# Performance work log

Measured on AMD Instinct MI355X. Metric: run time of the kernel, lower is better.

The kernel has to match this reference:

```python
import jax
import jax.numpy as jnp
from jax import lax


D_MODEL = 2048
BATCH = 1
SEQ = 8192
DEPTH = 2

CTX_LEN = 256
GRID_W = 64
Q_BLOCK = 128
ROPE_BASE = 10000.0
EPS = 1e-6
N_BRANCH = 4
BRANCH_W = 1024
CONV_W = 1024
CONV_K = 3
GQA_HEADS = 8
GQA_KV_HEADS = 2
GQA_GROUP = GQA_HEADS // GQA_KV_HEADS
GQA_HEAD_DIM = 128
GQA_KV_W = GQA_KV_HEADS * GQA_HEAD_DIM
MLA_HEADS = 8
MLA_Q_RANK = 512
MLA_KV_RANK = 512
MLA_NOPE = 128
MLA_ROPE = 64
MLA_V = 128
SGU_W = 1024
SGU_GROUPS = 8
SGU_CHUNK = 128
D_FF = 4 * D_MODEL

KV_COLS = 2 * GQA_KV_W + MLA_KV_RANK + MLA_ROPE
Q_COLS = GQA_HEADS * GQA_HEAD_DIM + MLA_Q_RANK
A_COLS = 3 * CONV_W
D_COLS = 2 * SGU_W
G_COLS = N_BRANCH * D_MODEL
IN_COLS = KV_COLS + Q_COLS + A_COLS + D_COLS + G_COLS
IN_SPLITS = (KV_COLS, KV_COLS + Q_COLS, KV_COLS + Q_COLS + A_COLS, KV_COLS + Q_COLS + A_COLS + D_COLS)
KV_SPLITS = (GQA_KV_W, 2 * GQA_KV_W, 2 * GQA_KV_W + MLA_KV_RANK)
Q_SPLITS = (GQA_HEADS * GQA_HEAD_DIM,)


def rms_norm(x, g):
    xf = x.astype(jnp.float32)
    y = xf * lax.rsqrt(jnp.mean(xf * xf, axis=-1, keepdims=True) + EPS)
    return (y * g.astype(jnp.float32)).astype(x.dtype)


def layer_norm(x, g, b):
    xf = x.astype(jnp.float32)
    mu = jnp.mean(xf, axis=-1, keepdims=True)
    xc = xf - mu
    y = xc * lax.rsqrt(jnp.mean(xc * xc, axis=-1, keepdims=True) + EPS)
    return (y * g.astype(jnp.float32) + b.astype(jnp.float32)).astype(x.dtype)


def modulate(x, g, shift, scale):
    return rms_norm(x, g) * (1 + scale) + shift


def adaln(cond, w, b):
    m = jax.nn.silu(cond) @ w + b
    if m.ndim == 2:
        m = m[:, None, :]
    return jnp.split(m, 6, axis=-1)


def axial_angles(n_tok, rot_dim):
    n_rows = n_tok // GRID_W
    row = jnp.repeat(jnp.arange(n_rows), GRID_W).astype(jnp.float32)
    col = jnp.tile(jnp.arange(GRID_W), n_rows).astype(jnp.float32)
    axis_dim = rot_dim // 2
    inv = ROPE_BASE ** (-jnp.arange(0, axis_dim, 2, dtype=jnp.float32) / axis_dim)
    return row[:, None] * inv, col[:, None] * inv


def rope_axis(x, ang):
    cos = jnp.cos(ang)[None, :, None, :].astype(x.dtype)
    sin = jnp.sin(ang)[None, :, None, :].astype(x.dtype)
    x1, x2 = jnp.split(x, 2, axis=-1)
    return jnp.concatenate([x1 * cos - x2 * sin, x1 * sin + x2 * cos], axis=-1)


def axial_rope(x, ang_row, ang_col):
    x_row, x_col = jnp.split(x, 2, axis=-1)
    return jnp.concatenate([rope_axis(x_row, ang_row), rope_axis(x_col, ang_col)], axis=-1)


def block_attention(q, k, v):
    B, S = q.shape[0], q.shape[1]
    n_blk = S // Q_BLOCK
    scale = q.shape[-1] ** -0.5
    qb = q.reshape((B, n_blk, Q_BLOCK) + q.shape[2:]).swapaxes(0, 1)

    def one_block(q_blk):
        s = jnp.einsum('bqhgd,bthd->bhgqt', q_blk, k).astype(jnp.float32) * scale
        p = jax.nn.softmax(s, axis=-1).astype(v.dtype)
        return jnp.einsum('bhgqt,bthe->bqhge', p, v)

    out = lax.map(one_block, qb)
    return out.swapaxes(0, 1).reshape((B, S) + out.shape[3:])


def short_conv(x, w):
    S = x.shape[1]
    pad = CONV_K // 2
    xp = jnp.pad(x, ((0, 0), (pad, pad), (0, 0)))
    out = xp[:, 0:S] * w[0]
    for tap in range(1, CONV_K):
        out = out + xp[:, tap:tap + S] * w[tap]
    return out


def spatial_gating(u, v, ln_g, ln_b, w_s, b_s):
    B, S, _ = v.shape
    n_chunk = S // SGU_CHUNK
    v = layer_norm(v, ln_g, ln_b)
    vc = v.reshape(B, n_chunk, SGU_CHUNK, SGU_GROUPS, SGU_W // SGU_GROUPS)
    mixed = jnp.einsum('gpq,bnqgc->bnpgc', w_s, vc) + b_s.T[:, :, None]
    return u * mixed.reshape(B, S, SGU_W)


def attn_kv(p_kv, lp, rope_b, rope_c):
    B, S, _ = p_kv.shape
    k_b, v_b, c_kv, k_r = jnp.split(p_kv, KV_SPLITS, axis=-1)
    k_b = rms_norm(k_b.reshape(B, S, GQA_KV_HEADS, GQA_HEAD_DIM), lp['k_norm_g'])
    v_b = v_b.reshape(B, S, GQA_KV_HEADS, GQA_HEAD_DIM)
    c_kv = rms_norm(c_kv, lp['mla_kv_norm_g'])
    kv = (c_kv @ lp['w_ukv']).reshape(B, S, MLA_HEADS, MLA_NOPE + MLA_V)
    k_nope, v_c = jnp.split(kv, (MLA_NOPE,), axis=-1)
    k_r = k_r[:, :, None, :]
    if rope_b is not None:
        k_b = axial_rope(k_b, *rope_b)
        k_r = axial_rope(k_r, *rope_c)
    k_c = jnp.concatenate([k_nope, jnp.broadcast_to(k_r, (B, S, MLA_HEADS, MLA_ROPE))], axis=-1)
    return k_b, v_b, k_c, v_c


def attn_q(p_q, lp, rope_b, rope_c):
    B, S, _ = p_q.shape
    q_b, c_q = jnp.split(p_q, Q_SPLITS, axis=-1)
    q_b = rms_norm(q_b.reshape(B, S, GQA_HEADS, GQA_HEAD_DIM), lp['q_norm_g'])
    c_q = rms_norm(c_q, lp['mla_q_norm_g'])
    q_c = (c_q @ lp['w_uq']).reshape(B, S, MLA_HEADS, MLA_NOPE + MLA_ROPE)
    q_nope, q_rope = jnp.split(q_c, (MLA_NOPE,), axis=-1)
    if rope_b is not None:
        q_b = axial_rope(q_b, *rope_b)
        q_rope = axial_rope(q_rope, *rope_c)
    q_b = q_b.reshape(B, S, GQA_KV_HEADS, GQA_GROUP, GQA_HEAD_DIM)
    q_c = jnp.concatenate([q_nope, q_rope], axis=-1)[:, :, :, None, :]
    return q_b, q_c


def token_mixer(h, lp, rope_b, rope_c, ctx_kv):
    B, S, _ = h.shape
    p = h @ lp['w_in']
    p_kv, p_q, p_a, p_d, p_g = jnp.split(p, IN_SPLITS, axis=-1)
    kv_self = attn_kv(p_kv, lp, rope_b, rope_c)
    if ctx_kv is None:
        k_b, v_b, k_c, v_c = kv_self
    else:
        k_b, v_b, k_c, v_c = [jnp.concatenate([kc, ks], axis=1) for kc, ks in zip(ctx_kv, kv_self)]
    q_b, q_c = attn_q(p_q, lp, rope_b, rope_c)
    y_b = block_attention(q_b, k_b, v_b).reshape(B, S, BRANCH_W)
    y_c = block_attention(q_c, k_c, v_c).reshape(B, S, BRANCH_W)
    gate_b, gate_c, x_a = jnp.split(p_a, 3, axis=-1)
    y_a = gate_b * short_conv(gate_c * x_a, lp['conv_w'])
    u, v = jnp.split(jax.nn.gelu(p_d), 2, axis=-1)
    y_d = spatial_gating(u, v, lp['sgu_ln_g'], lp['sgu_ln_b'], lp['sgu_w_s'], lp['sgu_b_s'])
    gates = jax.nn.sigmoid(p_g + lp['b_gate']).reshape(B, S, N_BRANCH, D_MODEL)
    ys = jnp.stack([y_a, y_b, y_c, y_d], axis=2)
    branch = jnp.einsum('bsie,ied->bsid', ys, lp['w_branch'])
    merged = jnp.sum(gates * branch, axis=2)
    return merged @ lp['w_out'], kv_self


def ffn(h, w1, w2):
    return jnp.square(jax.nn.relu(h @ w1)) @ w2


def setup_inputs(seed: int = 0) -> dict:
    key = jax.random.key(seed)
    ks = jax.random.split(key, 26)

    def nrm(i, shape, scale):
        return jax.random.normal(ks[i], shape, jnp.float32) * scale

    def gain(i, shape):
        return 1.0 + 0.02 * jax.random.normal(ks[i], shape, jnp.float32)

    L = DEPTH
    return {
        'x': nrm(0, (BATCH, SEQ, D_MODEL), 1.0),
        'c': nrm(1, (BATCH, D_MODEL), 1.0),
        'ctx': nrm(2, (BATCH, CTX_LEN, D_MODEL), 1.0),
        'c_ctx': nrm(3, (D_MODEL,), 1.0),
        'w_ada': nrm(4, (L, D_MODEL, 6 * D_MODEL), D_MODEL ** -0.5),
        'b_ada': nrm(5, (L, 6 * D_MODEL), 0.02),
        'norm_mix_g': gain(6, (L, D_MODEL)),
        'w_in': nrm(7, (L, D_MODEL, IN_COLS), D_MODEL ** -0.5),
        'b_gate': nrm(8, (L, G_COLS), 0.02),
        'conv_w': nrm(9, (L, CONV_K, CONV_W), CONV_K ** -0.5),
        'q_norm_g': gain(10, (L, GQA_HEAD_DIM)),
        'k_norm_g': gain(11, (L, GQA_HEAD_DIM)),
        'mla_q_norm_g': gain(12, (L, MLA_Q_RANK)),
        'mla_kv_norm_g': gain(13, (L, MLA_KV_RANK)),
        'w_uq': nrm(14, (L, MLA_Q_RANK, MLA_HEADS * (MLA_NOPE + MLA_ROPE)), MLA_Q_RANK ** -0.5),
        'w_ukv': nrm(15, (L, MLA_KV_RANK, MLA_HEADS * (MLA_NOPE + MLA_V)), MLA_KV_RANK ** -0.5),
        'sgu_ln_g': gain(16, (L, SGU_W)),
        'sgu_ln_b': nrm(17, (L, SGU_W), 0.02),
        'sgu_w_s': nrm(18, (L, SGU_GROUPS, SGU_CHUNK, SGU_CHUNK), SGU_CHUNK ** -0.5),
        'sgu_b_s': nrm(19, (L, SGU_GROUPS, SGU_CHUNK), 0.02),
        'w_branch': nrm(20, (L, N_BRANCH, BRANCH_W, D_MODEL), BRANCH_W ** -0.5),
        'w_out': nrm(21, (L, D_MODEL, D_MODEL), D_MODEL ** -0.5),
        'norm_ffn_g': gain(22, (L, D_MODEL)),
        'w_ff1': nrm(23, (L, D_MODEL, D_FF), D_MODEL ** -0.5),
        'w_ff2': nrm(24, (L, D_FF, D_MODEL), D_FF ** -0.5),
        'final_norm_g': gain(25, (D_MODEL,)),
    }


def reference(x, c, ctx, c_ctx, w_ada, b_ada, norm_mix_g, w_in, b_gate, conv_w, q_norm_g, k_norm_g,
              mla_q_norm_g, mla_kv_norm_g, w_uq, w_ukv, sgu_ln_g, sgu_ln_b, sgu_w_s, sgu_b_s,
              w_branch, w_out, norm_ffn_g, w_ff1, w_ff2, final_norm_g):
    S = x.shape[1]
    rope_b = axial_angles(S, GQA_HEAD_DIM)
    rope_c = axial_angles(S, MLA_ROPE)
    z = ctx
    for l in range(DEPTH):
        lp = {
            'w_in': w_in[l], 'b_gate': b_gate[l], 'conv_w': conv_w[l],
            'q_norm_g': q_norm_g[l], 'k_norm_g': k_norm_g[l],
            'mla_q_norm_g': mla_q_norm_g[l], 'mla_kv_norm_g': mla_kv_norm_g[l],
            'w_uq': w_uq[l], 'w_ukv': w_ukv[l],
            'sgu_ln_g': sgu_ln_g[l], 'sgu_ln_b': sgu_ln_b[l], 'sgu_w_s': sgu_w_s[l], 'sgu_b_s': sgu_b_s[l],
            'w_branch': w_branch[l], 'w_out': w_out[l],
        }
        sh1, sc1, g1, sh2, sc2, g2 = adaln(c, w_ada[l], b_ada[l])
        csh1, csc1, cg1, csh2, csc2, cg2 = adaln(c_ctx, w_ada[l], b_ada[l])
        hz = modulate(z, norm_mix_g[l], csh1, csc1)
        last = l == DEPTH - 1
        if last:
            ctx_kv = attn_kv(hz @ w_in[l][:, :KV_COLS], lp, None, None)
        else:
            mz, ctx_kv = token_mixer(hz, lp, None, None, None)
        hx = modulate(x, norm_mix_g[l], sh1, sc1)
        mx, _ = token_mixer(hx, lp, rope_b, rope_c, ctx_kv)
        x = x + g1 * mx
        x = x + g2 * ffn(modulate(x, norm_ffn_g[l], sh2, sc2), w_ff1[l], w_ff2[l])
        if not last:
            z = z + cg1 * mz
            z = z + cg2 * ffn(modulate(z, norm_ffn_g[l], csh2, csc2), w_ff1[l], w_ff2[l])
    return rms_norm(x, final_norm_g)
```

## Files before the change

kernel.hip:

```cpp
#include <hip/hip_runtime.h>
#include <hip/hip_cooperative_groups.h>
#include <cstdio>
#include <cstdint>
namespace cg = cooperative_groups;
#ifndef PHM
#define PHM 0xFFFF
#endif
#ifndef REP_F
#define REP_F 1
#endif
#ifndef REP_B
#define REP_B 1
#endif
#ifndef REP_J
#define REP_J 1
#endif
#ifndef REP_P0
#define REP_P0 1
#endif
#ifndef REP_SYNC
#define REP_SYNC 1
#endif
#ifndef REP_EW
#define REP_EW 1
#endif
#ifndef REP_G
#define REP_G 1
#endif
#ifndef REP_D
#define REP_D 1
#endif
#ifndef EN192
#define EN192 1
#endif
#ifndef EN128
#define EN128 1
#endif

#define LAS __attribute__((address_space(3)))
// ... 13 lines not shown
constexpr float EPS = 1e-6f;
constexpr int NWAVES = 8, NTHR = 512;

constexpr size_t MiB = 1u << 20;
constexpr size_t WS_MOD = 0;
constexpr size_t WS_TABB = 256 * 1024;
constexpr size_t WS_TABC = 320 * 1024;
constexpr size_t WS_STATS = 512 * 1024;
constexpr size_t WS_BAR = 768 * 1024;
constexpr int LDS_BARST = 134144;
constexpr size_t WS_W0 = 1 * MiB, W_LSTRIDE = 155 * MiB;
constexpr size_t WO_IN = 0, WO_UQ = 63 * MiB, WO_UKV = WO_UQ + 3 * MiB / 2, WO_BR = WO_UKV + 2 * MiB, WO_OUT = WO_BR + 16 * MiB,
                 WO_F1 = WO_OUT + 8 * MiB, WO_F2 = WO_F1 + 32 * MiB, WO_SG = WO_F2 + 32 * MiB;
constexpr size_t WS_H = 311 * MiB, WS_P = 344 * MiB, WS_KB = 604 * MiB, WS_KR = 609 * MiB, WS_QB = 611 * MiB, WS_CKVN = 628 * MiB,
                 WS_CQN = 637 * MiB, WS_QC = 646 * MiB, WS_KVU = 671 * MiB, WS_YS = 704 * MiB, WS_MRG = 770 * MiB, WS_MG = 836 * MiB,
                 WS_XS = 869 * MiB, WS_ZSLAB = 935 * MiB, WS_END = 967 * MiB;
constexpr size_t YS_STRIDE = (size_t)TALL * 1024;
static_assert(WO_SG + 2 * 8 * 128 * 128 <= W_LSTRIDE, "weights map");

constexpr int LDS_BYTES = 132 * 1024;

__device__ __forceinline__ float bf2f(bf16_t v) { return __uint_as_float(((unsigned)v) << 16); }
__device__ __forceinline__ float bf2f_s(short v) { return __uint_as_float(((unsigned)(unsigned short)v) << 16); }
__device__ __forceinline__ unsigned f2bf(float f) { unsigned u = __float_as_uint(f); return (u + 0x7fffu + ((u >> 16) & 1u)) >> 16; }
__device__ __forceinline__ unsigned pk2(float lo, float hi) { return f2bf(lo) | (f2bf(hi) << 16); }
__device__ __forceinline__ unsigned cvt_pk_bf16(float lo, float hi) { unsigned r; asm volatile("v_cvt_pk_bf16_f32 %0, %1, %2" : "=v"(r) : "v"(lo), "v"(hi)); return r; }
__device__ __forceinline__ float wave_sum(float v) {
#pragma unroll
    for (int o = 1; o < 64; o <<= 1) v += __shfl_xor(v, o);
    return v;
}
// ... 62 lines not shown
    }
    __device__ __forceinline__ int nt(const Unit&) const { return K / BK; }
    __device__ __forceinline__ const char* aptr(const Unit& u) const { return (const char*)(u.z ? A1 : A0) + (size_t)u.pm * BM * K * 2; }
    __device__ __forceinline__ const char* bptr(const Unit& u) const { return (const char*)(u.z ? B1 : B0) + (size_t)u.pn * BM * K * 2; }
};

__device__ __forceinline__ float gelu_tanh(float x) { const float t = 1.5957691216057308f * (x + 0.044715f * x * x * x); return x / (1.f + __expf(-t)); }
__device__ __forceinline__ float sigmoidf(float x) { return 1.f / (1.f + __expf(-x)); }

struct EpiAct {
    static constexpr bool PERM = true;
    __device__ __forceinline__ bool zero_after(const Unit&) const { return true; }
    bf16_t* O0; int ld0; bf16_t* O1; int ld1; const float* bias; int bias_col0; int gelu_lo, sig_lo; int fixed_act;
    __device__ __forceinline__ void operator()(f32x4 (&acc)[2][2][4][2], const Unit& u, int wr, int wc, int fr, int fq) const {
        bf16_t* base = u.z ? O1 : O0; const int ldc = u.z ? ld1 : ld0;
        const int act = fixed_act >= 0 ? fixed_act : (u.pn >= sig_lo ? 2 : (u.pn >= gelu_lo ? 1 : 0));
        const int row0 = u.pm * BM + wr * 64 + fr, col0 = u.pn * BM + wc * 32 + 8 * fq;
#pragma unroll
        for (int bj = 0; bj < 2; ++bj) {
            f32x4 b0 = (f32x4){0.f, 0.f, 0.f, 0.f}, b1 = b0;
            if (act == 2) { b0 = *(const f32x4*)(bias + (col0 + bj * HALF - bias_col0)); b1 = *(const f32x4*)(bias + (col0 + bj * HALF - bias_col0 + 4)); }
#pragma unroll
            for (int ai = 0; ai < 2; ++ai)
#pragma unroll
                for (int m = 0; m < 4; ++m) {
                    f32x4 v0 = acc[ai][bj][m][0], v1 = acc[ai][bj][m][1];
                    if (act == 1) {
#pragma unroll
                        for (int j = 0; j < 4; ++j) { v0[j] = gelu_tanh(v0[j]); v1[j] = gelu_tanh(v1[j]); }
                    } else if (act == 2) {
#pragma unroll
                        for (int j = 0; j < 4; ++j) { v0[j] = sigmoidf(v0[j] + b0[j]); v1[j] = sigmoidf(v1[j] + b1[j]); }
                    } else if (act == 3) {
#pragma unroll
                        for (int j = 0; j < 4; ++j) { float a = fmaxf(v0[j], 0.f), b = fmaxf(v1[j], 0.f); v0[j] = a * a; v1[j] = b * b; }
                    }
                    u32x4 w; w.x = cvt_pk_bf16(v0[0], v0[1]); w.y = cvt_pk_bf16(v0[2], v0[3]); w.z = cvt_pk_bf16(v1[0], v1[1]); w.w = cvt_pk_bf16(v1[2], v1[3]);
                    *(u32x4*)(base + (size_t)(row0 + ai * HALF + m * 16) * ldc + col0 + bj * HALF) = w;
                }
        }
    }
};
struct EpiGate {
    static constexpr bool PERM = true;
    const bf16_t* P; bf16_t* MG;
    __device__ __forceinline__ bool zero_after(const Unit& u) const { return u.z == 3; }
    __device__ __forceinline__ void operator()(f32x4 (&acc)[2][2][4][2], const Unit& u, int wr, int wc, int fr, int fq) const {
        const int row0 = u.pm * BM + wr * 64 + fr, col0 = u.pn * BM + wc * 32 + 8 * fq; const int z = u.z;
        const bf16_t* gbase = P + (size_t)row0 * NINP + P_G + z * DM + col0;
#pragma unroll
        for (int ai = 0; ai < 2; ++ai) {
            bf16x8 g[4][2], gn[4][2];
#pragma unroll
// ... 415 lines not shown
    const int lr = lane >> 4, lc = (lane & 15) * 4;
    f32x4 v[16];
#pragma unroll
    for (int i = 0; i < 16; ++i) v[i] = *(const f32x4*)(W + (size_t)(k0 + 4 * i + lr) * N + n0 + lc);
#pragma unroll
    for (int i = 0; i < 16; ++i) { LAS float* d = scr + (4 * i + lr) * 65 + lc; d[0] = v[i][0]; d[1] = v[i][1]; d[2] = v[i][2]; d[3] = v[i][3]; }
    asm volatile("s_waitcnt lgkmcnt(0)" ::: "memory");
    const int c = lane & 7; const int roff = (padmode && n0 >= 1088) ? 192 : 0;
#pragma unroll
    for (int j = 0; j < 8; ++j) { const int n = (lane >> 3) + 8 * j; const LAS float* s = scr + (8 * c) * 65 + n;
        u32x4 o; o.x = pk2(s[0 * 65], s[1 * 65]); o.y = pk2(s[2 * 65], s[3 * 65]); o.z = pk2(s[4 * 65], s[5 * 65]); o.w = pk2(s[6 * 65], s[7 * 65]);
        *(u32x4*)(WT + (size_t)(roff + n0 + n) * K + k0 + 8 * c) = o; }
    asm volatile("s_waitcnt lgkmcnt(0)" ::: "memory");
}

typedef const Params __attribute__((address_space(4))) KParams;
constexpr int TR_PER_L = 7968 + 192 + 256 + 2048 + 1024 + 4096 + 4096;
constexpr int TR_FIRST = 7968 + 192 + 256, TR_FF2 = TR_PER_L - 4096;
__device__ __forceinline__ void transpose_layer_item(KParams& p, unsigned char* ws, int l, int r, LAS float* scr, int lane) {
    unsigned char* wl = ws + WS_W0 + l * W_LSTRIDE;
    if (r < 7968) { transpose_item(p.in[I_WIN] + (size_t)l * DM * NIN, DM, NIN, (bf16_t*)(wl + WO_IN), true, scr, r, lane); return; } r -= 7968;
    if (r < 192) { transpose_item(p.in[I_WUQ] + (size_t)l * 512 * 1536, 512, 1536, (bf16_t*)(wl + WO_UQ), false, scr, r, lane); return; } r -= 192;
    if (r < 256) { transpose_item(p.in[I_WUKV] + (size_t)l * 512 * 2048, 512, 2048, (bf16_t*)(wl + WO_UKV), false, scr, r, lane); return; } r -= 256;
    if (r < 2048) { const int br = r >> 9; transpose_item(p.in[I_WBR] + (size_t)(l * 4 + br) * 1024 * DM, 1024, DM, (bf16_t*)(wl + WO_BR) + (size_t)br * DM * 1024, false, scr, r & 511, lane); return; } r -= 2048;
    if (r < 1024) { transpose_item(p.in[I_WOUT] + (size_t)l * DM * DM, DM, DM, (bf16_t*)(wl + WO_OUT), false, scr, r, lane); return; } r -= 1024;
    if (r < 4096) { transpose_item(p.in[I_WFF1] + (size_t)l * DM * DFF, DM, DFF, (bf16_t*)(wl + WO_F1), false, scr, r, lane); return; } r -= 4096;
    transpose_item(p.in[I_WFF2] + (size_t)l * DFF * DM, DFF, DM, (bf16_t*)(wl + WO_F2), false, scr, r, lane);
}
__global__ void __launch_bounds__(NTHR, 2) mega_fwd(Params p_arg) {
    extern __shared__ __attribute__((aligned(16))) unsigned char lds_raw[];
    cg::grid_group grid = cg::this_grid();
    LAS unsigned char* lds = (LAS unsigned char*)lds_raw;
    const int tid0 = threadIdx.x, wave = __builtin_amdgcn_readfirstlane(tid0 >> 6);
    const int G = gridDim.x;
#define PHASE_IDS() int tid = tid0; asm volatile("" : "+v"(tid)); const int lane = tid & 63; (void)lane
    const int NGW = G * NWAVES;
#define WS_PTRS() KParams* pk_ = (KParams*)__builtin_amdgcn_kernarg_segment_ptr(); asm volatile("" : "+s"(pk_)); KParams& p = *pk_;   \
    unsigned char* ws = p.ws; asm volatile("" : "+s"(ws)); int bx_ = blockIdx.x; asm volatile("" : "+s"(bx_)); const int bx = bx_, gw = bx * NWAVES + wave; (void)gw; \
    float* MOD = (float*)(ws + WS_MOD); float2* tabB = (float2*)(ws + WS_TABB); float2* tabC = (float2*)(ws + WS_TABC); float2* stats = (float2*)(ws + WS_STATS); \
    bf16_t* H = (bf16_t*)(ws + WS_H); bf16_t* P = (bf16_t*)(ws + WS_P); bf16_t* U = (bf16_t*)(ws + WS_P); \
    bf16_t* KB = (bf16_t*)(ws + WS_KB); bf16_t* KR = (bf16_t*)(ws + WS_KR); bf16_t* QB = (bf16_t*)(ws + WS_QB); \
    bf16_t* CKVN = (bf16_t*)(ws + WS_CKVN); bf16_t* CQN = (bf16_t*)(ws + WS_CQN); bf16_t* QC = (bf16_t*)(ws + WS_QC); bf16_t* KVU = (bf16_t*)(ws + WS_KVU); \
    bf16_t* YS = (bf16_t*)(ws + WS_YS); float* MRG = (float*)(ws + WS_MRG); bf16_t* MG = (bf16_t*)(ws + WS_MG); float* XS = (float*)(ws + WS_XS); float* ZSLAB = (float*)(ws + WS_ZSLAB); \
    (void)MOD; (void)tabB; (void)tabC; (void)stats; (void)H; (void)P; (void)U; (void)KB; (void)KR; (void)QB; (void)CKVN; (void)CQN; (void)QC; (void)KVU; (void)YS; (void)MRG; (void)MG; (void)XS; (void)ZSLAB
#define LAYER_PTRS() unsigned char* wl = ws + WS_W0 + l * W_LSTRIDE; \
    const bf16_t* Win_t = (const bf16_t*)(wl + WO_IN); const bf16_t* Wuq_t = (const bf16_t*)(wl + WO_UQ); const bf16_t* Wukv_t = (const bf16_t*)(wl + WO_UKV); \
    const bf16_t* Wbr_t = (const bf16_t*)(wl + WO_BR); const bf16_t* Wout_t = (const bf16_t*)(wl + WO_OUT); const bf16_t* W1_t = (const bf16_t*)(wl + WO_F1); \
    const bf16_t* W2_t = (const bf16_t*)(wl + WO_F2); const bf16_t* Wsg = (const bf16_t*)(wl + WO_SG); \
    const float* modx = MOD + (size_t)(l * 2 + 0) * 12288; const float* modz = MOD + (size_t)(l * 2 + 1) * 12288; \
    const float* xsrc = l0 ? p.in[I_X] : XS; const float* zsrc = l0 ? p.in[I_CTX] : XS + (size_t)SEQ * DM; \
    (void)Win_t; (void)Wuq_t; (void)Wukv_t; (void)Wbr_t; (void)Wout_t; (void)W1_t; (void)W2_t; (void)Wsg; (void)modx; (void)modz; (void)xsrc; (void)zsrc

    {
        if (blockIdx.x == 0) for (int i = tid0; i < XCD_BAR_WORDS; i += NTHR) ((unsigned*)(p_arg.ws + WS_BAR))[i] = 0u;
        if (tid0 < 2) ((volatile LAS unsigned*)(lds + LDS_BARST))[tid0] = 0u;
    }
#if (PHM & 1)
    for (int rp0_ = 0; rp0_ < REP_P0; ++rp0_)
// ... 90 lines not shown
            if (l0 && bx >= 31) {
                PHASE_IDS();
                LAS float* scr = (LAS float*)(lds + wave * 16640);
                for (int it = TR_FIRST + (bx - 31) * NWAVES + wave; it < TR_FF2; it += 225 * NWAVES) transpose_layer_item(p, ws, 0, it, scr, lane);
            }
        }
        #endif
        for (int rs_ = 0; rs_ < REP_SYNC; ++rs_) xcd_barrier(xb);

#if (PHM & 8)
        {
        WS_PTRS(); LAYER_PTRS();
        PHASE_IDS();
            const float* kng = p.in[I_KNG] + l * 128; const float* qng = p.in[I_QNG] + l * 128;
            const float* mqg = p.in[I_MQNG] + l * 512; const float* mkg = p.in[I_MKVNG] + l * 512; const float* cw = p.in[I_CONVW] + (size_t)l * 3 * 1024;
            for (int rew_ = 0; rew_ < REP_EW; ++rew_)
            for (int t = gw; t < TALL; t += NGW) {
                const bool isz = t >= SEQ, full = l0 || !isz; const bf16_t* pr = P + (size_t)t * NINP;
                const int li = lane & 31, hh = lane >> 5;
                const float2 csr = tabB[(t >> 6) * 32 + li], csc = tabB[(t & 63) * 32 + li];
                { const bf16_t* s = pr + P_KB + hh * 128 + li; float y0 = bf2f(s[0]), y1 = bf2f(s[32]), y2 = bf2f(s[64]), y3 = bf2f(s[96]);
                  const float r = rsqrtf(half_sum(y0 * y0 + y1 * y1 + y2 * y2 + y3 * y3) * (1.f / 128.f) + EPS);
                  y0 *= r * kng[li]; y1 *= r * kng[32 + li]; y2 *= r * kng[64 + li]; y3 *= r * kng[96 + li];
                  if (!isz) { const float a0 = y0 * csr.x - y1 * csr.y, a1 = y0 * csr.y + y1 * csr.x, a2 = y2 * csc.x - y3 * csc.y, a3 = y2 * csc.y + y3 * csc.x; y0 = a0; y1 = a1; y2 = a2; y3 = a3; }
                  bf16_t* d = KB + (size_t)t * 256 + hh * 128 + li; d[0] = (bf16_t)f2bf(y0); d[32] = (bf16_t)f2bf(y1); d[64] = (bf16_t)f2bf(y2); d[96] = (bf16_t)f2bf(y3); }
                { const bf16x8 v = *(const bf16x8*)(pr + P_CKV + lane * 8); float f[8], ss = 0.f;
#pragma unroll
                  for (int j = 0; j < 8; ++j) { f[j] = bf2f_s(v[j]); ss += f[j] * f[j]; }
                  const float r = rsqrtf(wave_sum(ss) * (1.f / 512.f) + EPS); u32x4 o;
                  o.x = pk2(f[0] * r * mkg[lane * 8 + 0], f[1] * r * mkg[lane * 8 + 1]); o.y = pk2(f[2] * r * mkg[lane * 8 + 2], f[3] * r * mkg[lane * 8 + 3]);
                  o.z = pk2(f[4] * r * mkg[lane * 8 + 4], f[5] * r * mkg[lane * 8 + 5]); o.w = pk2(f[6] * r * mkg[lane * 8 + 6], f[7] * r * mkg[lane * 8 + 7]);
                  *(u32x4*)(CKVN + (size_t)t * 512 + lane * 8) = o; }
                if (lane < 32) { const int ax = lane >> 4, i = lane & 15; const bf16_t* s = pr + P_KR + ax * 32 + i; float x1 = bf2f(s[0]), x2 = bf2f(s[16]);
                  if (!isz) { const float2 cs = tabC[(ax ? (t & 63) : (t >> 6)) * 16 + i]; const float a = x1 * cs.x - x2 * cs.y, b = x1 * cs.y + x2 * cs.x; x1 = a; x2 = b; }
                  bf16_t* d = KR + (size_t)t * 64 + ax * 32 + i; d[0] = (bf16_t)f2bf(x1); d[16] = (bf16_t)f2bf(x2); }
                if (full) {
#pragma unroll
                    for (int it = 0; it < 4; ++it) { const int hd = it * 2 + hh; const bf16_t* s = pr + P_QB + hd * 128 + li; float y0 = bf2f(s[0]), y1 = bf2f(s[32]), y2 = bf2f(s[64]), y3 = bf2f(s[96]);
                      const float r = rsqrtf(half_sum(y0 * y0 + y1 * y1 + y2 * y2 + y3 * y3) * (1.f / 128.f) + EPS);
                      y0 *= r * qng[li]; y1 *= r * qng[32 + li]; y2 *= r * qng[64 + li]; y3 *= r * qng[96 + li];
                      if (!isz) { const float a0 = y0 * csr.x - y1 * csr.y, a1 = y0 * csr.y + y1 * csr.x, a2 = y2 * csc.x - y3 * csc.y, a3 = y2 * csc.y + y3 * csc.x; y0 = a0; y1 = a1; y2 = a2; y3 = a3; }
                      bf16_t* d = QB + (size_t)t * 1024 + hd * 128 + li; d[0] = (bf16_t)f2bf(y0); d[32] = (bf16_t)f2bf(y1); d[64] = (bf16_t)f2bf(y2); d[96] = (bf16_t)f2bf(y3); }
                    { const bf16x8 v = *(const bf16x8*)(pr + P_CQ + lane * 8); float f[8], ss = 0.f;
#pragma unroll
                      for (int j = 0; j < 8; ++j) { f[j] = bf2f_s(v[j]); ss += f[j] * f[j]; }
                      const float r = rsqrtf(wave_sum(ss) * (1.f / 512.f) + EPS); u32x4 o;
                      o.x = pk2(f[0] * r * mqg[lane * 8 + 0], f[1] * r * mqg[lane * 8 + 1]); o.y = pk2(f[2] * r * mqg[lane * 8 + 2], f[3] * r * mqg[lane * 8 + 3]);
                      o.z = pk2(f[4] * r * mqg[lane * 8 + 4], f[5] * r * mqg[lane * 8 + 5]); o.w = pk2(f[6] * r * mqg[lane * 8 + 6], f[7] * r * mqg[lane * 8 + 7]);
                      *(u32x4*)(CQN + (size_t)t * 512 + lane * 8) = o; }
                    { const int tlo = isz ? SEQ : 0, thi = isz ? TALL : SEQ; const bool hp = t > tlo, hn = t + 1 < thi;
#pragma unroll
                      for (int q = 0; q < 2; ++q) { const int c = lane * 16 + q * 8;
                        const bf16x8 gb = *(const bf16x8*)(pr + P_GB + c), gc = *(const bf16x8*)(pr + P_GC + c), xa = *(const bf16x8*)(pr + P_XA + c);
                        bf16x8 gcp = gc, xap = xa, gcn = gc, xan = xa;
                        if (hp) { gcp = *(const bf16x8*)(pr - NINP + P_GC + c); xap = *(const bf16x8*)(pr - NINP + P_XA + c); }
                        if (hn) { gcn = *(const bf16x8*)(pr + NINP + P_GC + c); xan = *(const bf16x8*)(pr + NINP + P_XA + c); }
                        float y[8];
#pragma unroll
                        for (int j = 0; j < 8; ++j) { const float uc = bf2f_s(gc[j]) * bf2f_s(xa[j]); const float up = hp ? bf2f_s(gcp[j]) * bf2f_s(xap[j]) : 0.f; const float un = hn ? bf2f_s(gcn[j]) * bf2f_s(xan[j]) : 0.f;
                          y[j] = bf2f_s(gb[j]) * (cw[c + j] * up + cw[1024 + c + j] * uc + cw[2048 + c + j] * un); }
                        u32x4 o; o.x = pk2(y[0], y[1]); o.y = pk2(y[2], y[3]); o.z = pk2(y[4], y[5]); o.w = pk2(y[6], y[7]);
                        *(u32x4*)(YS + (size_t)t * 1024 + c) = o; } }
                    { const bf16x8 v0 = *(const bf16x8*)(pr + P_V + lane * 16), v1 = *(const bf16x8*)(pr + P_V + lane * 16 + 8); float f[16], s = 0.f;
#pragma unroll
                      for (int j = 0; j < 8; ++j) { f[j] = bf2f_s(v0[j]); f[8 + j] = bf2f_s(v1[j]); s += f[j] + f[8 + j]; }
                      const float mean = wave_sum(s) * (1.f / 1024.f); float q = 0.f;
#pragma unroll
                      for (int j = 0; j < 16; ++j) { const float d = f[j] - mean; q += d * d; }
                      const float rstd = rsqrtf(wave_sum(q) * (1.f / 1024.f) + EPS);
                      if (lane == 0) stats[t] = make_float2(mean, rstd); }
                }
            }
        }
        #endif
        for (int rs_ = 0; rs_ < REP_SYNC; ++rs_) xcd_barrier(xb);

#if (PHM & 16)
        {
        WS_PTRS(); LAYER_PTRS();
            pg8::SchedDual S{CQN, Wuq_t, CKVN, Wukv_t, 512, nMq, nMq * 6, TALL / 256, (TALL / 256) * 8, G, bx};
            pg8::EpiAct E{QC, 1536, KVU, 2048, nullptr, 0, 1 << 30, 1 << 30, 0};
            int nrepd = REP_D; asm volatile("" : "+s"(nrepd));
            for (int rep = 0; rep < nrepd; ++rep) pg8::gemm_phase<pg8::EpiAct, pg8::SchedDual, true, true>(lds, 512, S, E);
            __syncthreads();
        PHASE_IDS();
            const float* lng = p.in[I_SLNG] + l * 1024; const float* lnb = p.in[I_SLNB] + l * 1024; const float* bs = p.in[I_SBS] + l * 1024;
            LAS bf16_t* VnT = (LAS bf16_t*)lds;
            const int r32 = lane & 31, hi = lane >> 5;
            for (int rew_ = 0; rew_ < REP_EW; ++rew_)
            for (int item = bx; item < (TQ / 128) * 8; item += G) {
                const int ch = item >> 3, g = item & 7, t0 = ch * 128;
                { const int q = tid >> 2, cs = (tid & 3) * 32; const float2 st = stats[t0 + q]; const bf16_t* src = P + (size_t)(t0 + q) * NINP + P_V + g * 128 + cs;
#pragma unroll
                  for (int k4 = 0; k4 < 4; ++k4) { const bf16x8 v = *(const bf16x8*)(src + k4 * 8);
#pragma unroll
                    for (int j = 0; j < 8; ++j) { const int c = cs + k4 * 8 + j; const float f = (bf2f_s(v[j]) - st.x) * st.y * lng[g * 128 + c] + lnb[g * 128 + c]; VnT[c * 136 + q] = (bf16_t)f2bf(f); } } }
                __syncthreads();
                const int pb = wave >> 1, cb0 = (wave & 1) * 2;
                f32x16 acc0 = {}, acc1 = {};
                const bf16_t* Ap = Wsg + (size_t)g * 16384 + (pb * 32 + r32) * 128 + hi * 8;
#pragma unroll
                for (int ks = 0; ks < 8; ++ks) { const bf16x8 a = *(const bf16x8*)(Ap + ks * 16);
                    const bf16x8 b0 = *(const LAS bf16x8*)(VnT + ((cb0 * 32 + r32) * 136 + ks * 16 + hi * 8)), b1 = *(const LAS bf16x8*)(VnT + (((cb0 + 1) * 32 + r32) * 136 + ks * 16 + hi * 8));
                    acc0 = __builtin_amdgcn_mfma_f32_32x32x16_bf16(a, b0, acc0, 0, 0, 0); acc1 = __builtin_amdgcn_mfma_f32_32x32x16_bf16(a, b1, acc1, 0, 0, 0); }
#pragma unroll
// ... 4 lines not shown
            }
        }
        #endif
        for (int rs_ = 0; rs_ < REP_SYNC; ++rs_) xcd_barrier(xb);

#if (PHM & 32)
        {
        WS_PTRS(); LAYER_PTRS();
            const int h = bx & 7, qb = bx >> 3;
            const int nun = 1;
            const bool zmla = l0 && bx < 8, zgqa = l0 && bx >= 8 && bx < 16;
            int nrepF = REP_F; asm volatile("" : "+s"(nrepF));
#if EN192
            for (int ui = 0; ui < (zmla ? 2 : 1) * nrepF; ++ui) {
                const bool zu = zmla && (ui & 1); const size_t r0 = zu ? (size_t)SEQ : (size_t)qb * 256; const size_t k0 = zu ? (size_t)SEQ : 0; const int seq = zu ? CTXL : TALL;
                att::attn_body<192, 1536, 2048, 64, 2048, 1024>(QC + r0 * 1536 + h * 192, KVU + k0 * 2048 + h * 256, KR + k0 * 64, KVU + k0 * 2048 + h * 256 + 128,
                                    YS + 2 * YS_STRIDE + r0 * 1024 + h * 128, seq, (char*)lds_raw, !zu, (int)r0, tabC);
            }
#endif
#if EN128
            for (int ui = 0; ui < (zgqa ? 2 : 1) * nrepF; ++ui) {
                const bool zu = zgqa && (ui & 1); const size_t r0 = zu ? (size_t)SEQ : (size_t)qb * 256; const size_t k0 = zu ? (size_t)SEQ : 0; const int seq = zu ? CTXL : TALL;
                att::attn_body<128, 1024, 256, 64, NINP, 1024>(QB + r0 * 1024 + h * 128, KB + k0 * 256 + (h >> 2) * 128, nullptr, P + k0 * NINP + P_VB + (h >> 2) * 128,
                                    YS + 1 * YS_STRIDE + r0 * 1024 + h * 128, seq, (char*)lds_raw, false, 0, tabC);
            }
#endif
        }
        #endif
        for (int rs_ = 0; rs_ < REP_SYNC; ++rs_) xcd_barrier(xb);

#if (PHM & 64)
        {
        WS_PTRS(); LAYER_PTRS();
            pg8::SchedBranch S{YS, Wbr_t, 1024, nMq, nMq * 8, G, bx, YS_STRIDE, (size_t)DM * 1024};
            pg8::EpiGate E{P, MG};
            int nrep = REP_G; asm volatile("" : "+s"(nrep));
            for (int rep = 0; rep < nrep; ++rep) pg8::gemm_phase<pg8::EpiGate, pg8::SchedBranch, true, true>(lds, 1024, S, E);
            if (l0 && bx >= 8) {
// ... 110 lines not shown
```

Before: 4.716 ms.

## Store attention K/V in head-major contiguous layout and restructure post-projection pass

The elementwise post-projection pass now writes GQA keys and a copied V into head-major buffers with stride 128, and the up-projection epilogue writes MLA K/V per head contiguously. The attention kernels then read compact K/V rows instead of strided rows from wide activation buffers. The per-row work is moved into a templated helper that preloads norm and conv weights into registers, splits the context rows into a lighter path, and issues loads up front. This adds an extra V copy and workspace, and the SGU loop order is reversed per block.

```diff
diff --git a/kernel.hip b/kernel.hip
--- a/kernel.hip
+++ b/kernel.hip
@@ -23,6 +23,12 @@
 #endif
 #ifndef REP_EW
 #define REP_EW 1
+#endif
+#ifndef REP_C
+#define REP_C 1
+#endif
+#ifndef REP_S
+#define REP_S 1
 #endif
 #ifndef REP_G
 #define REP_G 1
@@ -66,7 +72,7 @@
                  WO_F1 = WO_OUT + 8 * MiB, WO_F2 = WO_F1 + 32 * MiB, WO_SG = WO_F2 + 32 * MiB;
 constexpr size_t WS_H = 311 * MiB, WS_P = 344 * MiB, WS_KB = 604 * MiB, WS_KR = 609 * MiB, WS_QB = 611 * MiB, WS_CKVN = 628 * MiB,
                  WS_CQN = 637 * MiB, WS_QC = 646 * MiB, WS_KVU = 671 * MiB, WS_YS = 704 * MiB, WS_MRG = 770 * MiB, WS_MG = 836 * MiB,
-                 WS_XS = 869 * MiB, WS_ZSLAB = 935 * MiB, WS_END = 967 * MiB;
+                 WS_XS = 869 * MiB, WS_ZSLAB = 935 * MiB, WS_VBC = 967 * MiB, WS_END = 972 * MiB;
 constexpr size_t YS_STRIDE = (size_t)TALL * 1024;
 static_assert(WO_SG + 2 * 8 * 128 * 128 <= W_LSTRIDE, "weights map");
 
@@ -159,6 +165,7 @@
     bf16_t* O0; int ld0; bf16_t* O1; int ld1; const float* bias; int bias_col0; int gelu_lo, sig_lo; int fixed_act;
     __device__ __forceinline__ void operator()(f32x4 (&acc)[2][2][4][2], const Unit& u, int wr, int wc, int fr, int fq) const {
         bf16_t* base = u.z ? O1 : O0; const int ldc = u.z ? ld1 : ld0;
+        const bool hsplit = u.z && ld1 == 0;
         const int act = fixed_act >= 0 ? fixed_act : (u.pn >= sig_lo ? 2 : (u.pn >= gelu_lo ? 1 : 0));
         const int row0 = u.pm * BM + wr * 64 + fr, col0 = u.pn * BM + wc * 32 + 8 * fq;
 #pragma unroll
@@ -181,7 +188,8 @@
                         for (int j = 0; j < 4; ++j) { float a = fmaxf(v0[j], 0.f), b = fmaxf(v1[j], 0.f); v0[j] = a * a; v1[j] = b * b; }
                     }
                     u32x4 w; w.x = cvt_pk_bf16(v0[0], v0[1]); w.y = cvt_pk_bf16(v0[2], v0[3]); w.z = cvt_pk_bf16(v1[0], v1[1]); w.w = cvt_pk_bf16(v1[2], v1[3]);
-                    *(u32x4*)(base + (size_t)(row0 + ai * HALF + m * 16) * ldc + col0 + bj * HALF) = w;
+                    if (hsplit) *(u32x4*)(base + ((size_t)(bj * 8 + u.pn) * TALL + (row0 + ai * HALF + m * 16)) * 128 + wc * 32 + 8 * fq) = w;
+                    else *(u32x4*)(base + (size_t)(row0 + ai * HALF + m * 16) * ldc + col0 + bj * HALF) = w;
                 }
         }
     }
@@ -627,6 +635,81 @@
     asm volatile("s_waitcnt lgkmcnt(0)" ::: "memory");
 }
 
+struct Post1 { const bf16_t* P; bf16_t *KB, *VBC, *CKVN, *KR, *QB, *CQN, *YS; float2* stats; const float2 *tabB, *tabC; };
+template <bool FULL> __device__ __forceinline__ void post1_row(const Post1& A, const int t, const int lane, const float (&kn)[4], const float (&qn)[4], const float (&mk)[8], const float (&mq)[8], const float (&cwr)[3][16]) {
+    const bf16_t* P = A.P; bf16_t *KB = A.KB, *VBC = A.VBC, *CKVN = A.CKVN, *KR = A.KR, *QB = A.QB, *CQN = A.CQN, *YS = A.YS; float2* stats = A.stats; const float2 *tabB = A.tabB, *tabC = A.tabC;
+    const int li = lane & 31, hh = lane >> 5;
+                const bool isz = t >= SEQ; const bf16_t* pr = P + (size_t)t * NINP;
+                const int tlo = isz ? SEQ : 0, thi = isz ? TALL : SEQ; const bool hp = t > tlo, hn = t + 1 < thi;
+                const float2 csr = tabB[(t >> 6) * 32 + li], csc = tabB[(t & 63) * 32 + li];
+                const float2 csk = tabC[((lane & 16) ? (t & 63) : (t >> 6)) * 16 + (lane & 15)];
+                bf16_t kbv[4], qbv[4][4], krv[2];
+#pragma unroll
+                for (int j = 0; j < 4; ++j) kbv[j] = pr[P_KB + hh * 128 + 32 * j + li];
+                krv[0] = pr[P_KR + (li >> 4) * 32 + (li & 15)]; krv[1] = pr[P_KR + (li >> 4) * 32 + 16 + (li & 15)];
+                const u32x2 vbv = *(const u32x2*)(pr + P_VB + lane * 4);
+                const bf16x8 ckv = *(const bf16x8*)(pr + P_CKV + lane * 8);
+                bf16x8 cqv, gb[2], gc[2], xa[2], gcp[2], xap[2], gcn[2], xan[2], sv[2];
+                if constexpr (FULL) {
+#pragma unroll
+                    for (int it = 0; it < 4; ++it)
+#pragma unroll
+                        for (int j = 0; j < 4; ++j) qbv[it][j] = pr[P_QB + (it * 2 + hh) * 128 + 32 * j + li];
+                    cqv = *(const bf16x8*)(pr + P_CQ + lane * 8);
+#pragma unroll
+                    for (int q = 0; q < 2; ++q) { const int c = lane * 16 + q * 8;
+                        gb[q] = *(const bf16x8*)(pr + P_GB + c); gc[q] = *(const bf16x8*)(pr + P_GC + c); xa[q] = *(const bf16x8*)(pr + P_XA + c);
+                        const bf16_t* pp = hp ? pr - NINP : pr; const bf16_t* pn = hn ? pr + NINP : pr;
+                        gcp[q] = *(const bf16x8*)(pp + P_GC + c); xap[q] = *(const bf16x8*)(pp + P_XA + c);
+                        gcn[q] = *(const bf16x8*)(pn + P_GC + c); xan[q] = *(const bf16x8*)(pn + P_XA + c);
+                        sv[q] = *(const bf16x8*)(pr + P_V + c); }
+                }
+                { float y0 = bf2f(kbv[0]), y1 = bf2f(kbv[1]), y2 = bf2f(kbv[2]), y3 = bf2f(kbv[3]);
+                  const float r = rsqrtf(half_sum(y0 * y0 + y1 * y1 + y2 * y2 + y3 * y3) * (1.f / 128.f) + EPS);
+                  y0 *= r * kn[0]; y1 *= r * kn[1]; y2 *= r * kn[2]; y3 *= r * kn[3];
+                  if (!isz) { const float a0 = y0 * csr.x - y1 * csr.y, a1 = y0 * csr.y + y1 * csr.x, a2 = y2 * csc.x - y3 * csc.y, a3 = y2 * csc.y + y3 * csc.x; y0 = a0; y1 = a1; y2 = a2; y3 = a3; }
+                  bf16_t* d = KB + ((size_t)hh * TALL + t) * 128 + li; d[0] = (bf16_t)f2bf(y0); d[32] = (bf16_t)f2bf(y1); d[64] = (bf16_t)f2bf(y2); d[96] = (bf16_t)f2bf(y3); }
+                *(u32x2*)(VBC + ((size_t)hh * TALL + t) * 128 + li * 4) = vbv;
+                { float f[8], ss = 0.f;
+#pragma unroll
+                  for (int j = 0; j < 8; ++j) { f[j] = bf2f_s(ckv[j]); ss += f[j] * f[j]; }
+                  const float r = rsqrtf(wave_sum(ss) * (1.f / 512.f) + EPS); u32x4 o;
+                  o.x = pk2(f[0] * r * mk[0], f[1] * r * mk[1]); o.y = pk2(f[2] * r * mk[2], f[3] * r * mk[3]); o.z = pk2(f[4] * r * mk[4], f[5] * r * mk[5]); o.w = pk2(f[6] * r * mk[6], f[7] * r * mk[7]);
+                  *(u32x4*)(CKVN + (size_t)t * 512 + lane * 8) = o; }
+                if (lane < 32) { const int ax = lane >> 4, i = lane & 15; float x1 = bf2f(krv[0]), x2 = bf2f(krv[1]);
+                  if (!isz) { const float a = x1 * csk.x - x2 * csk.y, b2 = x1 * csk.y + x2 * csk.x; x1 = a; x2 = b2; }
+                  bf16_t* d = KR + (size_t)t * 64 + ax * 32 + i; d[0] = (bf16_t)f2bf(x1); d[16] = (bf16_t)f2bf(x2); }
+                if constexpr (FULL) {
+#pragma unroll
+                    for (int it = 0; it < 4; ++it) { const int hd = it * 2 + hh; float y0 = bf2f(qbv[it][0]), y1 = bf2f(qbv[it][1]), y2 = bf2f(qbv[it][2]), y3 = bf2f(qbv[it][3]);
+                      const float r = rsqrtf(half_sum(y0 * y0 + y1 * y1 + y2 * y2 + y3 * y3) * (1.f / 128.f) + EPS);
+                      y0 *= r * qn[0]; y1 *= r * qn[1]; y2 *= r * qn[2]; y3 *= r * qn[3];
+                      if (!isz) { const float a0 = y0 * csr.x - y1 * csr.y, a1 = y0 * csr.y + y1 * csr.x, a2 = y2 * csc.x - y3 * csc.y, a3 = y2 * csc.y + y3 * csc.x; y0 = a0; y1 = a1; y2 = a2; y3 = a3; }
+                      bf16_t* d = QB + (size_t)t * 1024 + hd * 128 + li; d[0] = (bf16_t)f2bf(y0); d[32] = (bf16_t)f2bf(y1); d[64] = (bf16_t)f2bf(y2); d[96] = (bf16_t)f2bf(y3); }
+                    { float f[8], ss = 0.f;
+#pragma unroll
+                      for (int j = 0; j < 8; ++j) { f[j] = bf2f_s(cqv[j]); ss += f[j] * f[j]; }
+                      const float r = rsqrtf(wave_sum(ss) * (1.f / 512.f) + EPS); u32x4 o;
+                      o.x = pk2(f[0] * r * mq[0], f[1] * r * mq[1]); o.y = pk2(f[2] * r * mq[2], f[3] * r * mq[3]); o.z = pk2(f[4] * r * mq[4], f[5] * r * mq[5]); o.w = pk2(f[6] * r * mq[6], f[7] * r * mq[7]);
+                      *(u32x4*)(CQN + (size_t)t * 512 + lane * 8) = o; }
+#pragma unroll
+                    for (int q = 0; q < 2; ++q) { const int c = lane * 16 + q * 8; float y[8];
+#pragma unroll
+                        for (int j = 0; j < 8; ++j) { const float uc = bf2f_s(gc[q][j]) * bf2f_s(xa[q][j]); const float up = hp ? bf2f_s(gcp[q][j]) * bf2f_s(xap[q][j]) : 0.f; const float un = hn ? bf2f_s(gcn[q][j]) * bf2f_s(xan[q][j]) : 0.f;
+                          y[j] = bf2f_s(gb[q][j]) * (cwr[0][q * 8 + j] * up + cwr[1][q * 8 + j] * uc + cwr[2][q * 8 + j] * un); }
+                        u32x4 o; o.x = pk2(y[0], y[1]); o.y = pk2(y[2], y[3]); o.z = pk2(y[4], y[5]); o.w = pk2(y[6], y[7]);
+                        *(u32x4*)(YS + (size_t)t * 1024 + c) = o; }
+                    { float f[16], s = 0.f;
+#pragma unroll
+                      for (int j = 0; j < 8; ++j) { f[j] = bf2f_s(sv[0][j]); f[8 + j] = bf2f_s(sv[1][j]); s += f[j] + f[8 + j]; }
+                      const float mean = wave_sum(s) * (1.f / 1024.f); float qq = 0.f;
+#pragma unroll
+                      for (int j = 0; j < 16; ++j) { const float d = f[j] - mean; qq += d * d; }
+                      const float rstd = rsqrtf(wave_sum(qq) * (1.f / 1024.f) + EPS);
+                      if (lane == 0) stats[t] = make_float2(mean, rstd); }
+                }
+}
+
 typedef const Params __attribute__((address_space(4))) KParams;
 constexpr int TR_PER_L = 7968 + 192 + 256 + 2048 + 1024 + 4096 + 4096;
 constexpr int TR_FIRST = 7968 + 192 + 256, TR_FF2 = TR_PER_L - 4096;
@@ -654,7 +737,7 @@
     bf16_t* H = (bf16_t*)(ws + WS_H); bf16_t* P = (bf16_t*)(ws + WS_P); bf16_t* U = (bf16_t*)(ws + WS_P); \
     bf16_t* KB = (bf16_t*)(ws + WS_KB); bf16_t* KR = (bf16_t*)(ws + WS_KR); bf16_t* QB = (bf16_t*)(ws + WS_QB); \
     bf16_t* CKVN = (bf16_t*)(ws + WS_CKVN); bf16_t* CQN = (bf16_t*)(ws + WS_CQN); bf16_t* QC = (bf16_t*)(ws + WS_QC); bf16_t* KVU = (bf16_t*)(ws + WS_KVU); \
-    bf16_t* YS = (bf16_t*)(ws + WS_YS); float* MRG = (float*)(ws + WS_MRG); bf16_t* MG = (bf16_t*)(ws + WS_MG); float* XS = (float*)(ws + WS_XS); float* ZSLAB = (float*)(ws + WS_ZSLAB); \
+    bf16_t* YS = (bf16_t*)(ws + WS_YS); float* MRG = (float*)(ws + WS_MRG); bf16_t* MG = (bf16_t*)(ws + WS_MG); float* XS = (float*)(ws + WS_XS); float* ZSLAB = (float*)(ws + WS_ZSLAB); bf16_t* VBC = (bf16_t*)(ws + WS_VBC); (void)VBC; \
     (void)MOD; (void)tabB; (void)tabC; (void)stats; (void)H; (void)P; (void)U; (void)KB; (void)KR; (void)QB; (void)CKVN; (void)CQN; (void)QC; (void)KVU; (void)YS; (void)MRG; (void)MG; (void)XS; (void)ZSLAB
 #define LAYER_PTRS() unsigned char* wl = ws + WS_W0 + l * W_LSTRIDE; \
     const bf16_t* Win_t = (const bf16_t*)(wl + WO_IN); const bf16_t* Wuq_t = (const bf16_t*)(wl + WO_UQ); const bf16_t* Wukv_t = (const bf16_t*)(wl + WO_UKV); \
@@ -775,62 +858,20 @@
         PHASE_IDS();
             const float* kng = p.in[I_KNG] + l * 128; const float* qng = p.in[I_QNG] + l * 128;
             const float* mqg = p.in[I_MQNG] + l * 512; const float* mkg = p.in[I_MKVNG] + l * 512; const float* cw = p.in[I_CONVW] + (size_t)l * 3 * 1024;
-            for (int rew_ = 0; rew_ < REP_EW; ++rew_)
-            for (int t = gw; t < TALL; t += NGW) {
-                const bool isz = t >= SEQ, full = l0 || !isz; const bf16_t* pr = P + (size_t)t * NINP;
-                const int li = lane & 31, hh = lane >> 5;
-                const float2 csr = tabB[(t >> 6) * 32 + li], csc = tabB[(t & 63) * 32 + li];
-                { const bf16_t* s = pr + P_KB + hh * 128 + li; float y0 = bf2f(s[0]), y1 = bf2f(s[32]), y2 = bf2f(s[64]), y3 = bf2f(s[96]);
-                  const float r = rsqrtf(half_sum(y0 * y0 + y1 * y1 + y2 * y2 + y3 * y3) * (1.f / 128.f) + EPS);
-                  y0 *= r * kng[li]; y1 *= r * kng[32 + li]; y2 *= r * kng[64 + li]; y3 *= r * kng[96 + li];
-                  if (!isz) { const float a0 = y0 * csr.x - y1 * csr.y, a1 = y0 * csr.y + y1 * csr.x, a2 = y2 * csc.x - y3 * csc.y, a3 = y2 * csc.y + y3 * csc.x; y0 = a0; y1 = a1; y2 = a2; y3 = a3; }
-                  bf16_t* d = KB + (size_t)t * 256 + hh * 128 + li; d[0] = (bf16_t)f2bf(y0); d[32] = (bf16_t)f2bf(y1); d[64] = (bf16_t)f2bf(y2); d[96] = (bf16_t)f2bf(y3); }
-                { const bf16x8 v = *(const bf16x8*)(pr + P_CKV + lane * 8); float f[8], ss = 0.f;
-#pragma unroll
-                  for (int j = 0; j < 8; ++j) { f[j] = bf2f_s(v[j]); ss += f[j] * f[j]; }
-                  const float r = rsqrtf(wave_sum(ss) * (1.f / 512.f) + EPS); u32x4 o;
-                  o.x = pk2(f[0] * r * mkg[lane * 8 + 0], f[1] * r * mkg[lane * 8 + 1]); o.y = pk2(f[2] * r * mkg[lane * 8 + 2], f[3] * r * mkg[lane * 8 + 3]);
-                  o.z = pk2(f[4] * r * mkg[lane * 8 + 4], f[5] * r * mkg[lane * 8 + 5]); o.w = pk2(f[6] * r * mkg[lane * 8 + 6], f[7] * r * mkg[lane * 8 + 7]);
-                  *(u32x4*)(CKVN + (size_t)t * 512 + lane * 8) = o; }
-                if (lane < 32) { const int ax = lane >> 4, i = lane & 15; const bf16_t* s = pr + P_KR + ax * 32 + i; float x1 = bf2f(s[0]), x2 = bf2f(s[16]);
-                  if (!isz) { const float2 cs = tabC[(ax ? (t & 63) : (t >> 6)) * 16 + i]; const float a = x1 * cs.x - x2 * cs.y, b = x1 * cs.y + x2 * cs.x; x1 = a; x2 = b; }
-                  bf16_t* d = KR + (size_t)t * 64 + ax * 32 + i; d[0] = (bf16_t)f2bf(x1); d[16] = (bf16_t)f2bf(x2); }
-                if (full) {
-#pragma unroll
-                    for (int it = 0; it < 4; ++it) { const int hd = it * 2 + hh; const bf16_t* s = pr + P_QB + hd * 128 + li; float y0 = bf2f(s[0]), y1 = bf2f(s[32]), y2 = bf2f(s[64]), y3 = bf2f(s[96]);
-                      const float r = rsqrtf(half_sum(y0 * y0 + y1 * y1 + y2 * y2 + y3 * y3) * (1.f / 128.f) + EPS);
-                      y0 *= r * qng[li]; y1 *= r * qng[32 + li]; y2 *= r * qng[64 + li]; y3 *= r * qng[96 + li];
-                      if (!isz) { const float a0 = y0 * csr.x - y1 * csr.y, a1 = y0 * csr.y + y1 * csr.x, a2 = y2 * csc.x - y3 * csc.y, a3 = y2 * csc.y + y3 * csc.x; y0 = a0; y1 = a1; y2 = a2; y3 = a3; }
-                      bf16_t* d = QB + (size_t)t * 1024 + hd * 128 + li; d[0] = (bf16_t)f2bf(y0); d[32] = (bf16_t)f2bf(y1); d[64] = (bf16_t)f2bf(y2); d[96] = (bf16_t)f2bf(y3); }
-                    { const bf16x8 v = *(const bf16x8*)(pr + P_CQ + lane * 8); float f[8], ss = 0.f;
-#pragma unroll
-                      for (int j = 0; j < 8; ++j) { f[j] = bf2f_s(v[j]); ss += f[j] * f[j]; }
-                      const float r = rsqrtf(wave_sum(ss) * (1.f / 512.f) + EPS); u32x4 o;
-                      o.x = pk2(f[0] * r * mqg[lane * 8 + 0], f[1] * r * mqg[lane * 8 + 1]); o.y = pk2(f[2] * r * mqg[lane * 8 + 2], f[3] * r * mqg[lane * 8 + 3]);
-                      o.z = pk2(f[4] * r * mqg[lane * 8 + 4], f[5] * r * mqg[lane * 8 + 5]); o.w = pk2(f[6] * r * mqg[lane * 8 + 6], f[7] * r * mqg[lane * 8 + 7]);
-                      *(u32x4*)(CQN + (size_t)t * 512 + lane * 8) = o; }
-                    { const int tlo = isz ? SEQ : 0, thi = isz ? TALL : SEQ; const bool hp = t > tlo, hn = t + 1 < thi;
-#pragma unroll
-                      for (int q = 0; q < 2; ++q) { const int c = lane * 16 + q * 8;
-                        const bf16x8 gb = *(const bf16x8*)(pr + P_GB + c), gc = *(const bf16x8*)(pr + P_GC + c), xa = *(const bf16x8*)(pr + P_XA + c);
-                        bf16x8 gcp = gc, xap = xa, gcn = gc, xan = xa;
-                        if (hp) { gcp = *(const bf16x8*)(pr - NINP + P_GC + c); xap = *(const bf16x8*)(pr - NINP + P_XA + c); }
-                        if (hn) { gcn = *(const bf16x8*)(pr + NINP + P_GC + c); xan = *(const bf16x8*)(pr + NINP + P_XA + c); }
-                        float y[8];
-#pragma unroll
-                        for (int j = 0; j < 8; ++j) { const float uc = bf2f_s(gc[j]) * bf2f_s(xa[j]); const float up = hp ? bf2f_s(gcp[j]) * bf2f_s(xap[j]) : 0.f; const float un = hn ? bf2f_s(gcn[j]) * bf2f_s(xan[j]) : 0.f;
-                          y[j] = bf2f_s(gb[j]) * (cw[c + j] * up + cw[1024 + c + j] * uc + cw[2048 + c + j] * un); }
-                        u32x4 o; o.x = pk2(y[0], y[1]); o.y = pk2(y[2], y[3]); o.z = pk2(y[4], y[5]); o.w = pk2(y[6], y[7]);
-                        *(u32x4*)(YS + (size_t)t * 1024 + c) = o; } }
-                    { const bf16x8 v0 = *(const bf16x8*)(pr + P_V + lane * 16), v1 = *(const bf16x8*)(pr + P_V + lane * 16 + 8); float f[16], s = 0.f;
-#pragma unroll
-                      for (int j = 0; j < 8; ++j) { f[j] = bf2f_s(v0[j]); f[8 + j] = bf2f_s(v1[j]); s += f[j] + f[8 + j]; }
-                      const float mean = wave_sum(s) * (1.f / 1024.f); float q = 0.f;
-#pragma unroll
-                      for (int j = 0; j < 16; ++j) { const float d = f[j] - mean; q += d * d; }
-                      const float rstd = rsqrtf(wave_sum(q) * (1.f / 1024.f) + EPS);
-                      if (lane == 0) stats[t] = make_float2(mean, rstd); }
-                }
+            const int li = lane & 31, hh = lane >> 5;
+            float kn[4], qn[4], mk[8], mq[8], cwr[3][16];
+#pragma unroll
+            for (int j = 0; j < 4; ++j) { kn[j] = kng[32 * j + li]; qn[j] = qng[32 * j + li]; }
+#pragma unroll
+            for (int j = 0; j < 8; ++j) { mk[j] = mkg[lane * 8 + j]; mq[j] = mqg[lane * 8 + j]; }
+#pragma unroll
+            for (int tp = 0; tp < 3; ++tp)
+#pragma unroll
+                for (int j = 0; j < 16; ++j) cwr[tp][j] = cw[tp * 1024 + lane * 16 + j];
+            const Post1 A1{P, KB, VBC, CKVN, KR, QB, CQN, YS, stats, tabB, tabC};
+            for (int rew_ = 0; rew_ < REP_EW * REP_C; ++rew_) {
+                for (int t = gw; t < TQ; t += NGW) post1_row<true>(A1, t, lane, kn, qn, mk, mq, cwr);
+                if (!l0) for (int t = SEQ + gw; t < TALL; t += NGW) post1_row<false>(A1, t, lane, kn, qn, mk, mq, cwr);
             }
         }
         #endif
@@ -840,7 +881,7 @@
         {
         WS_PTRS(); LAYER_PTRS();
             pg8::SchedDual S{CQN, Wuq_t, CKVN, Wukv_t, 512, nMq, nMq * 6, TALL / 256, (TALL / 256) * 8, G, bx};
-            pg8::EpiAct E{QC, 1536, KVU, 2048, nullptr, 0, 1 << 30, 1 << 30, 0};
+            pg8::EpiAct E{QC, 1536, KVU, 0, nullptr, 0, 1 << 30, 1 << 30, 0};
             int nrepd = REP_D; asm volatile("" : "+s"(nrepd));
             for (int rep = 0; rep < nrepd; ++rep) pg8::gemm_phase<pg8::EpiAct, pg8::SchedDual, true, true>(lds, 512, S, E);
             __syncthreads();
@@ -848,8 +889,8 @@
             const float* lng = p.in[I_SLNG] + l * 1024; const float* lnb = p.in[I_SLNB] + l * 1024; const float* bs = p.in[I_SBS] + l * 1024;
             LAS bf16_t* VnT = (LAS bf16_t*)lds;
             const int r32 = lane & 31, hi = lane >> 5;
-            for (int rew_ = 0; rew_ < REP_EW; ++rew_)
-            for (int item = bx; item < (TQ / 128) * 8; item += G) {
+            for (int rew_ = 0; rew_ < REP_EW * REP_S; ++rew_)
+            for (int item = G - 1 - bx; item < (TQ / 128) * 8; item += G) {
                 const int ch = item >> 3, g = item & 7, t0 = ch * 128;
                 { const int q = tid >> 2, cs = (tid & 3) * 32; const float2 st = stats[t0 + q]; const bf16_t* src = P + (size_t)(t0 + q) * NINP + P_V + g * 128 + cs;
 #pragma unroll
@@ -884,14 +925,14 @@
 #if EN192
             for (int ui = 0; ui < (zmla ? 2 : 1) * nrepF; ++ui) {
                 const bool zu = zmla && (ui & 1); const size_t r0 = zu ? (size_t)SEQ : (size_t)qb * 256; const size_t k0 = zu ? (size_t)SEQ : 0; const int seq = zu ? CTXL : TALL;
-                att::attn_body<192, 1536, 2048, 64, 2048, 1024>(QC + r0 * 1536 + h * 192, KVU + k0 * 2048 + h * 256, KR + k0 * 64, KVU + k0 * 2048 + h * 256 + 128,
+                att::attn_body<192, 1536, 128, 64, 128, 1024>(QC + r0 * 1536 + h * 192, KVU + ((size_t)h * TALL + k0) * 128, KR + k0 * 64, KVU + ((size_t)(8 + h) * TALL + k0) * 128,
                                     YS + 2 * YS_STRIDE + r0 * 1024 + h * 128, seq, (char*)lds_raw, !zu, (int)r0, tabC);
             }
 #endif
 #if EN128
             for (int ui = 0; ui < (zgqa ? 2 : 1) * nrepF; ++ui) {
                 const bool zu = zgqa && (ui & 1); const size_t r0 = zu ? (size_t)SEQ : (size_t)qb * 256; const size_t k0 = zu ? (size_t)SEQ : 0; const int seq = zu ? CTXL : TALL;
-                att::attn_body<128, 1024, 256, 64, NINP, 1024>(QB + r0 * 1024 + h * 128, KB + k0 * 256 + (h >> 2) * 128, nullptr, P + k0 * NINP + P_VB + (h >> 2) * 128,
+                att::attn_body<128, 1024, 128, 64, 128, 1024>(QB + r0 * 1024 + h * 128, KB + ((size_t)(h >> 2) * TALL + k0) * 128, nullptr, VBC + ((size_t)(h >> 2) * TALL + k0) * 128,
                                     YS + 1 * YS_STRIDE + r0 * 1024 + h * 128, seq, (char*)lds_raw, false, 0, tabC);
             }
 #endif
```

New measurement: 4.647 ms. No clear change (-1.5%).
